# Optimization experiments

Measured on AMD Instinct MI355X. Metric: run time of the kernel, lower is better.

The kernel has to match this reference:

```python
"""Hybrid bidirectional encoder trunk: interleaved chunked gMLP spatial-gating layers and FNet-style grouped Fourier mixing layers, each followed by a dense SwiGLU FFN.

Inputs:  x_prompt (BATCH, SEQ, D_MODEL), x_sample (DEC_BATCH, DEC_SEQ, D_MODEL), plus the shared weights.
Outputs: (y_prompt (BATCH, SEQ, D_MODEL), y_sample (DEC_BATCH, DEC_SEQ, D_MODEL)).
Layer i uses token mixer (i mod 2): 0 -> chunked gMLP spatial gating, 1 -> grouped 2-D Fourier mixing.
"""
import jax, jax.numpy as jnp
from jax import lax

D_MODEL = 4096
BATCH = 8
SEQ = 2048
DEPTH = 2
DEC_BATCH = 2
DEC_SEQ = 4096

N_MIXERS = 2
N_A_LAYERS = (DEPTH + 1) // 2
N_B_LAYERS = DEPTH // 2
CHUNK = 128
D_U = D_MODEL
A_HEADS = 32
A_HEAD_DIM = D_U // A_HEADS
B_GROUPS = 8
B_GROUP_DIM = D_MODEL // B_GROUPS
D_FF = -(-8 * D_MODEL // (3 * 256)) * 256
EPS = 1e-6


def rmsnorm(x, g):
    xf = x.astype(jnp.float32)
    r = lax.rsqrt(jnp.mean(xf * xf, axis=-1, keepdims=True) + EPS)
    return (xf * r * g.astype(jnp.float32)).astype(x.dtype)


def layernorm(x, g, b):
    xf = x.astype(jnp.float32)
    mu = jnp.mean(xf, axis=-1, keepdims=True)
    xc = xf - mu
    r = lax.rsqrt(jnp.mean(xc * xc, axis=-1, keepdims=True) + EPS)
    return (xc * r * g.astype(jnp.float32) + b.astype(jnp.float32)).astype(x.dtype)


def gmlp_mixer(h, w_in, ln_g, ln_b, w_s, b_s, w_out):
    B, S, _ = h.shape
    z = jax.nn.gelu(h @ w_in)
    u, v = jnp.split(z, 2, axis=-1)
    v = layernorm(v, ln_g, ln_b)
    v = v.reshape(B, S // CHUNK, CHUNK, A_HEADS, A_HEAD_DIM)
    s = jnp.einsum('hpq,bcqhd->bcphd', w_s, v) + jnp.transpose(b_s)[None, None, :, :, None]
    s = s.reshape(B, S, D_U)
    return (u * s) @ w_out


def fourier_mixer(h, w_out):
    B, S, D = h.shape
    hf = h.astype(jnp.float32).reshape(B, S, B_GROUPS, B_GROUP_DIM)
    y = jnp.fft.fft2(hf, axes=(1, 3), norm='ortho').real
    y = y.astype(h.dtype).reshape(B, S, D)
    return y @ w_out


def swiglu(h, w_gate, w_up, w_down):
    return (jax.nn.silu(h @ w_gate) * (h @ w_up)) @ w_down


def trunk(x, a_norm_g, a_w_in, a_ln_g, a_ln_b, a_w_s, a_b_s, a_w_out,
          b_norm_g, b_w_out, ffn_norm_g, ffn_w_gate, ffn_w_up, ffn_w_down, final_norm_g):
    for i in range(DEPTH):
        j = i // N_MIXERS
        if i % N_MIXERS == 0:
            x = x + gmlp_mixer(rmsnorm(x, a_norm_g[j]), a_w_in[j], a_ln_g[j], a_ln_b[j],
                               a_w_s[j], a_b_s[j], a_w_out[j])
        else:
            x = x + fourier_mixer(rmsnorm(x, b_norm_g[j]), b_w_out[j])
        x = x + swiglu(rmsnorm(x, ffn_norm_g[i]), ffn_w_gate[i], ffn_w_up[i], ffn_w_down[i])
    return rmsnorm(x, final_norm_g)


def setup_inputs(seed: int = 0) -> dict:
    key = jax.random.key(seed)
    ks = jax.random.split(key, 20)

    def nrm(k, shape, scale):
        return jax.random.normal(k, shape, jnp.float32) * scale

    return {
        "x_prompt": nrm(ks[0], (BATCH, SEQ, D_MODEL), 1.0),
        "x_sample": nrm(ks[1], (DEC_BATCH, DEC_SEQ, D_MODEL), 1.0),
        "a_norm_g": 1.0 + nrm(ks[2], (N_A_LAYERS, D_MODEL), 0.02),
        "a_w_in": nrm(ks[3], (N_A_LAYERS, D_MODEL, 2 * D_U), D_MODEL ** -0.5),
        "a_ln_g": 1.0 + nrm(ks[4], (N_A_LAYERS, D_U), 0.02),
        "a_ln_b": nrm(ks[5], (N_A_LAYERS, D_U), 0.02),
        "a_w_s": nrm(ks[6], (N_A_LAYERS, A_HEADS, CHUNK, CHUNK), CHUNK ** -0.5),
        "a_b_s": 1.0 + nrm(ks[7], (N_A_LAYERS, A_HEADS, CHUNK), 0.02),
        "a_w_out": nrm(ks[8], (N_A_LAYERS, D_U, D_MODEL), D_U ** -0.5),
        "b_norm_g": 1.0 + nrm(ks[9], (N_B_LAYERS, D_MODEL), 0.02),
        "b_w_out": nrm(ks[10], (N_B_LAYERS, D_MODEL, D_MODEL), D_MODEL ** -0.5),
        "ffn_norm_g": 1.0 + nrm(ks[11], (DEPTH, D_MODEL), 0.02),
        "ffn_w_gate": nrm(ks[12], (DEPTH, D_MODEL, D_FF), D_MODEL ** -0.5),
        "ffn_w_up": nrm(ks[13], (DEPTH, D_MODEL, D_FF), D_MODEL ** -0.5),
        "ffn_w_down": nrm(ks[14], (DEPTH, D_FF, D_MODEL), D_FF ** -0.5),
        "final_norm_g": 1.0 + nrm(ks[15], (D_MODEL,), 0.02),
    }


def reference(x_prompt, x_sample, a_norm_g, a_w_in, a_ln_g, a_ln_b, a_w_s, a_b_s, a_w_out,
              b_norm_g, b_w_out, ffn_norm_g, ffn_w_gate, ffn_w_up, ffn_w_down, final_norm_g):
    y_prompt = trunk(x_prompt, a_norm_g, a_w_in, a_ln_g, a_ln_b, a_w_s, a_b_s, a_w_out,
                     b_norm_g, b_w_out, ffn_norm_g, ffn_w_gate, ffn_w_up, ffn_w_down, final_norm_g)
    y_sample = trunk(x_sample, a_norm_g, a_w_in, a_ln_g, a_ln_b, a_w_s, a_b_s, a_w_out,
                     b_norm_g, b_w_out, ffn_norm_g, ffn_w_gate, ffn_w_up, ffn_w_down, final_norm_g)
    return (y_prompt, y_sample)
```

## Files before the change

### kernel.hip

```cpp
#include <hip/hip_runtime.h>
#include <cstdio>
#include <cstdint>

#ifndef MK_N_LAUNCHES
#define MK_N_LAUNCHES 1
#endif

namespace pg8 {
#define PG8_LAS __attribute__((address_space(3)))
typedef unsigned short bf16_t;
typedef short bf16x8 __attribute__((ext_vector_type(8)));
typedef float f32x4 __attribute__((ext_vector_type(4)));
typedef float f32x2 __attribute__((ext_vector_type(2)));
typedef unsigned u32x4 __attribute__((ext_vector_type(4)));
constexpr int BM = 256, BK = 64, HALF = 128, HTB = HALF * BK * 2  , STAGE_BYTES = 8 * HTB, NXCD = 8, WGM = 8;

__host__ __device__ __forceinline__ int lds_byte(int r, int c) { const int st = (r >> 4) * 2 + (c >> 5), rr = r & 15, cc = c & 31, ob = rr * 64 + cc * 2; return st * 1024 + (ob ^ (((ob >> 9) & 1) << 5)); }
__host__ __device__ __forceinline__ void stage_rc(int b, int& R, int& C) { const int st = b / 1024, sb = b % 1024, swz = sb ^ (((sb >> 9) & 1) << 5); R = (st >> 1) * 16 + swz / 64; C = (st & 1) * 32 + (swz % 64) / 2; }
__host__ __device__ __forceinline__ int perm32(int rho) { const int n = rho >> 4, i = rho & 15; return 8 * (i >> 2) + 4 * n + (i & 3); }

struct Unit { int pm, pn, aux; };
struct Gemm { const bf16_t* A; const bf16_t* Bt; int lda, ldb, K; size_t a_aux, b_aux; size_t a_tile, b_tile; int ksA, ksB; };

struct Order {
// ... 63 lines not shown
    }
};
struct EpiRes {
    static constexpr bool PERM = false;
    const float* base0; const float* base1; int split_pm; float* out; int ldc;
    __device__ __forceinline__ void operator()(const f32x4 (&acc)[2][2][4][2], const Unit& u, int wr, int wc, int fr, int fq) const {
        const float* bp = (u.pm < split_pm) ? base0 + (size_t)u.pm * BM * ldc : base1 + (size_t)(u.pm - split_pm) * BM * ldc;
        float* op = out + (size_t)u.pm * BM * ldc;
        const int col0 = u.pn * BM + wc * 32 + 4 * fq;
#pragma unroll
        for (int ai = 0; ai < 2; ++ai)
#pragma unroll
            for (int m = 0; m < 4; ++m) { const size_t off = (size_t)(ai * HALF + wr * 64 + m * 16 + fr) * ldc + col0;
#pragma unroll
                for (int bj = 0; bj < 2; ++bj)
#pragma unroll
                    for (int n = 0; n < 2; ++n) { const f32x4 bs = *(const f32x4*)(bp + off + bj * HALF + n * 16); *(f32x4*)(op + off + bj * HALF + n * 16) = bs + acc[ai][bj][m][n]; }
                asm volatile("" ::: "memory"); }
    }
};
struct FoldGeom { int ntp, tpp, tps, kpp, kps, nbp; };
struct OrderFour {
    int ntile, nwg, G, c; FoldGeom fg;
    __device__ __forceinline__ void init(int ntile_, int ngrp, int G_, int c_, FoldGeom fg_) { ntile = ntile_; nwg = ntile_ * 2 * ngrp; G = G_; c = c_; fg = fg_; }
    __device__ __forceinline__ bool next(int i, Unit& u) const {
        const long L = (long)i * G + c; if (L >= nwg) return false;
        int wgid = (int)L; { const int q = nwg / NXCD, r = nwg % NXCD, xcd = wgid % NXCD, off = wgid / NXCD; wgid = (xcd < r ? xcd * (q + 1) : r * (q + 1) + (xcd - r) * q) + off; }
        const int per = ntile * 2; u.aux = wgid / per; const int w = wgid - u.aux * per, ft = w >> 1;
        const bool ho = (ft < fg.ntp) ? ((ft % fg.tpp) >= (fg.tpp + 1) / 2) : (((ft - fg.ntp) % fg.tps) >= (fg.tps + 1) / 2);
        u.pm = (w & 1) + (ho ? 2 : 0); u.pn = ft; return true;
    }
};
struct EpiFourA {
    static constexpr bool PERM = true;
    bf16_t* T; FoldGeom fg;
    __device__ __forceinline__ void operator()(const f32x4 (&acc)[2][2][4][2], const Unit& u, int wr, int wc, int fr, int fq) const {
        const int ft = u.pn; int KP, tt; size_t tb;
        if (ft < fg.ntp) { const int b = ft / fg.tpp; tt = ft - b * fg.tpp; KP = fg.kpp; tb = (size_t)b * 4096 * fg.kpp; }
        else { const int b = (ft - fg.ntp) / fg.tps; tt = (ft - fg.ntp) - b * fg.tps; KP = fg.kps; tb = (size_t)fg.nbp * 4096 * fg.kpp + (size_t)b * 4096 * fg.kps; }
        const int j0 = tt * BM + wc * 32 + 8 * fq, r0 = u.pm * BM + wr * 64 + fr;
        bf16_t* base = T + tb + j0;
#pragma unroll
        for (int ai = 0; ai < 2; ++ai)
#pragma unroll
            for (int m = 0; m < 4; ++m) { const int k2 = (r0 + ai * HALF + m * 16) & 511;
                bf16_t* p = base + (size_t)(u.aux * 512 + k2) * (size_t)KP;
#pragma unroll
                for (int bj = 0; bj < 2; ++bj) *(u32x4*)(p + bj * HALF) = pack8(acc[ai][bj][m][0], acc[ai][bj][m][1]); }
    }
};

template <class Epi, class Sched = Order, bool ALIGN_EPI = true>
__device__ __forceinline__ void gemm_phase(PG8_LAS unsigned char* lds, const Gemm g, const Sched& S, const Epi& E) {
    const int tid = threadIdx.x, wid = __builtin_amdgcn_readfirstlane(tid >> 6), lane = tid & 63, wr = wid >> 2, wc = wid & 3, fr = lane & 15, fq = lane >> 4;
    const int K = g.K, nt = K / BK;
    unsigned voffA[2], voffB[2];
#pragma unroll
    for (int i = 0; i < 2; ++i) { int R, C; stage_rc(tid * 16 + i * 8192, R, C); const int Rb = Epi::PERM ? ((R & ~31) + perm32(R & 31)) : R;
        voffA[i] = (unsigned)(R * g.lda + C) * 2u; voffB[i] = (unsigned)(Rb * g.ldb + C) * 2u; }
    const size_t ksA = (size_t)g.ksA, ksB = (size_t)g.ksB;
    const size_t hsA = (size_t)HALF * g.lda * 2, hsB = (size_t)HALF * g.ldb * 2;
    const unsigned ldsw = (unsigned)wid * 1024u;
    const int aoff = lds_byte(wr * 64 + fr, fq * 8), boff = lds_byte(wc * 32 + fr, fq * 8);
#define PG8_SA(b, h) (((b) * 2 + (h)) * HTB)
#define PG8_SB(b, h) ((4 + (b) * 2 + (h)) * HTB)
#define PG8_STAGE(bufoff, gbase, voff) do { _Pragma("unroll") for (int _i = 0; _i < 2; ++_i) \
        __builtin_amdgcn_global_load_lds((const unsigned*)((const char*)(gbase) + (voff)[_i]), (PG8_LAS unsigned*)(lds + (bufoff) + ldsw + _i * 8192), 16, 0, 0); } while (0)
#define PG8_LDA(dst, b, h) do { _Pragma("unroll") for (int m = 0; m < 4; ++m) _Pragma("unroll") for (int k = 0; k < 2; ++k) dst[m][k] = *(const PG8_LAS bf16x8*)(lds + PG8_SA(b, h) + aoff + m * 2048 + k * 1024); } while (0)
#define PG8_LDB(dst, b, h) do { _Pragma("unroll") for (int n = 0; n < 2; ++n) _Pragma("unroll") for (int k = 0; k < 2; ++k) dst[n][k] = *(const PG8_LAS bf16x8*)(lds + PG8_SB(b, h) + boff + n * 2048 + k * 1024); } while (0)
#define PG8_MMA(ai, bj, At, Bt) do { __builtin_amdgcn_s_setprio(1); _Pragma("unroll") for (int m = 0; m < 4; ++m) _Pragma("unroll") for (int n = 0; n < 2; ++n) _Pragma("unroll") for (int k = 0; k < 2; ++k) \
        acc[ai][bj][m][n] = __builtin_amdgcn_mfma_f32_16x16x32_bf16(Bt[n][k], At[m][k], acc[ai][bj][m][n], 0, 0, 0); __builtin_amdgcn_s_setprio(0); } while (0)
#define PG8_WAIT_V(n) asm volatile("s_waitcnt vmcnt(" #n ")" ::: "memory")
#define PG8_WAIT_L(n) asm volatile("s_waitcnt lgkmcnt(" #n ")" ::: "memory")
#define PG8_BAR __builtin_amdgcn_s_barrier()
#define PG8_SCHED __builtin_amdgcn_sched_barrier(0)
#define PG8_APTR(u) ((const char*)g.A + ((size_t)(u).pm * g.a_tile + (size_t)(u).aux * g.a_aux) * 2)
#define PG8_BPTR(u) ((const char*)g.Bt + ((size_t)(u).pn * g.b_tile + (size_t)(u).aux * g.b_aux) * 2)
    Unit cur, nxt; int ui = 0;
    if (!S.next(0, cur)) return;
    f32x4 acc[2][2][4][2];
#pragma unroll
    for (int a = 0; a < 2; ++a)
#pragma unroll
        for (int b = 0; b < 2; ++b)
#pragma unroll
            for (int m = 0; m < 4; ++m)
#pragma unroll
                for (int n = 0; n < 2; ++n) acc[a][b][m][n] = (f32x4){0.f, 0.f, 0.f, 0.f};
    bf16x8 At[4][2], B0[2][2], B1[2][2];
    const char* cA = PG8_APTR(cur); const char* cB = PG8_BPTR(cur);
    PG8_STAGE(PG8_SB(0, 0), cB, voffB); PG8_STAGE(PG8_SB(0, 1), cB + hsB, voffB); PG8_STAGE(PG8_SA(0, 0), cA, voffA); PG8_STAGE(PG8_SA(0, 1), cA + hsA, voffA);
    if (wr == 1) PG8_BAR;
    PG8_WAIT_V(2); PG8_BAR;
    PG8_STAGE(PG8_SB(1, 0), cB + ksB, voffB); PG8_STAGE(PG8_SA(1, 0), cA + ksA, voffA); PG8_STAGE(PG8_SB(1, 1), cB + hsB + ksB, voffB);
    PG8_WAIT_V(6); PG8_BAR;
    for (;;) {
        const bool has_next = S.next(ui + 1, nxt);
        const char* nA = has_next ? PG8_APTR(nxt) : cA; const char* nB = has_next ? PG8_BPTR(nxt) : cB;
        for (int t = 0; t < nt; t += 2) {
            const bool last = (t == nt - 2);
            const char* a1 = cA + (size_t)(t + 1) * ksA;
            const char* a2 = last ? nA : cA + (size_t)(t + 2) * ksA; const char* b2 = last ? nB : cB + (size_t)(t + 2) * ksB;
            const char* a3 = a2 + ksA; const char* b3 = b2 + ksB;
            PG8_LDB(B0, 0, 0); PG8_LDB(B1, 0, 1); PG8_SCHED; PG8_LDA(At, 0, 0); PG8_STAGE(PG8_SA(1, 1), a1 + hsA, voffA);
            PG8_WAIT_V(8); PG8_WAIT_L(0); PG8_BAR; PG8_MMA(0, 0, At, B0); PG8_MMA(0, 1, At, B1); PG8_BAR; PG8_SCHED;
            PG8_LDA(At, 0, 1); PG8_STAGE(PG8_SB(0, 0), b2, voffB); PG8_STAGE(PG8_SB(0, 1), b2 + hsB, voffB); PG8_STAGE(PG8_SA(0, 0), a2, voffA);
            PG8_WAIT_V(8); PG8_WAIT_L(0); PG8_BAR; PG8_MMA(1, 0, At, B0); PG8_MMA(1, 1, At, B1); PG8_BAR; PG8_SCHED;
            PG8_LDB(B0, 1, 0); PG8_LDB(B1, 1, 1); PG8_SCHED; PG8_LDA(At, 1, 0); PG8_STAGE(PG8_SA(0, 1), a2 + hsA, voffA);
            PG8_WAIT_V(8); PG8_WAIT_L(0); PG8_BAR; PG8_MMA(0, 0, At, B0); PG8_MMA(0, 1, At, B1); PG8_BAR; PG8_SCHED;
            PG8_LDA(At, 1, 1); PG8_STAGE(PG8_SB(1, 0), b3, voffB); PG8_STAGE(PG8_SB(1, 1), b3 + hsB, voffB); PG8_STAGE(PG8_SA(1, 0), a3, voffA);
            PG8_WAIT_V(8); PG8_WAIT_L(0); PG8_BAR; PG8_MMA(1, 0, At, B0); PG8_MMA(1, 1, At, B1); PG8_BAR; PG8_SCHED;
        }
        if constexpr (ALIGN_EPI) { if (wr == 0) PG8_BAR; }
        E(acc, cur, wr, wc, fr, fq);
        if (!has_next) break;
#pragma unroll
        for (int a = 0; a < 2; ++a)
#pragma unroll
            for (int b = 0; b < 2; ++b)
#pragma unroll
                for (int m = 0; m < 4; ++m)
#pragma unroll
                    for (int n = 0; n < 2; ++n) acc[a][b][m][n] = (f32x4){0.f, 0.f, 0.f, 0.f};
        cur = nxt; cA = nA; cB = nB; ++ui;
        if constexpr (ALIGN_EPI) { if (wr == 1) PG8_BAR; }
    }
    PG8_WAIT_V(0);
    if constexpr (!ALIGN_EPI) { if (wr == 0) PG8_BAR; }
    PG8_BAR;
#undef PG8_SA
#undef PG8_SB
#undef PG8_STAGE
#undef PG8_LDA
#undef PG8_LDB
#undef PG8_MMA
#undef PG8_WAIT_V
#undef PG8_WAIT_L
#undef PG8_BAR
#undef PG8_SCHED
#undef PG8_APTR
#undef PG8_BPTR
}
}

constexpr int NWAVES = 8;
constexpr int DM = 4096, DFF = 11008, NB_P = 8, S_P = 2048, NB_S = 2, S_S = 4096;
constexpr int M_P = NB_P * S_P, M_S = NB_S * S_S, MT = M_P + M_S;
constexpr int NHEAD = 32, CHUNK = 128, HD = 128, NGRP = 8, GD = 512;
constexpr float EPS = 1e-6f;
constexpr int KP_P = S_P + 256, KP_S = S_S + 256;
constexpr int FT_P = KP_P / 256, FT_S = KP_S / 256, NFT = NB_P * FT_P + NB_S * FT_S;
constexpr int N_PHASES = 15;
constexpr int N_LAUNCHES = MK_N_LAUNCHES;
static_assert(N_LAUNCHES == 1 || N_LAUNCHES == N_PHASES, "MK_N_LAUNCHES must be 1 or 15");

constexpr size_t MiB = 1u << 20;
constexpr size_t WS_CTL = 0, CTL_ZERO_BYTES = 1 * MiB;
constexpr size_t WS_WIN = 1 * MiB;
constexpr size_t WS_WOA = WS_WIN + (size_t)2 * DM * DM * 2;
constexpr size_t WS_WOB = WS_WOA + (size_t)DM * DM * 2;
constexpr size_t WS_WGU = WS_WOB + (size_t)DM * DM * 2;
constexpr size_t WGU_BYTES = (size_t)2 * DFF * DM * 2;
constexpr size_t WS_WD = WS_WGU + 2 * WGU_BYTES;
constexpr size_t WD_BYTES = (size_t)DM * DFF * 2;
constexpr size_t WS_WSB = WS_WD + 2 * WD_BYTES;
constexpr size_t WS_D512 = WS_WSB + 1 * MiB;
constexpr size_t WS_ADP = WS_D512 + 1 * MiB;
constexpr size_t WS_ADS = WS_ADP + (size_t)S_P * 2 * S_P * 2;
constexpr size_t WS_XN = WS_ADS + (size_t)S_S * 2 * S_S * 2;
constexpr size_t WS_BIG = WS_XN + (size_t)MT * DM * 2;
constexpr size_t BIG_T_OFF = 256 * MiB;
static_assert((size_t)NFT * 256 * DM * 2 <= BIG_T_OFF && BIG_T_OFF + ((size_t)NB_P * KP_P + (size_t)NB_S * KP_S) * DM * 2 <= (size_t)MT * DFF * 2, "fold + T inside BIG");
constexpr size_t WS_END = WS_BIG + (size_t)MT * DFF * 2;
static_assert(WS_WSB % 256 == 0 && WS_XN % 256 == 0 && WS_BIG % 256 == 0, "alignment");
constexpr int CW_TMO = 0;
constexpr int CW_BAR = 4096;

constexpr int RING_OFF = 0, RING_BYTES = 131072;
constexpr int LDSCTL_OFF = RING_BYTES, MISC_OFF = LDSCTL_OFF + 320;
constexpr int LDS_BYTES = 147456;

#define GAS __attribute__((address_space(1)))
#define LAS __attribute__((address_space(3)))
typedef unsigned short bf16;
typedef unsigned v4u __attribute__((ext_vector_type(4)));
typedef unsigned v2u __attribute__((ext_vector_type(2)));
typedef float f32x4 __attribute__((ext_vector_type(4)));
typedef short bf16x8 __attribute__((ext_vector_type(8)));
typedef GAS unsigned gu32;
#define RLX_AGENT __ATOMIC_RELAXED, __HIP_MEMORY_SCOPE_AGENT
__device__ __forceinline__ unsigned pk2(float lo, float hi) { return pg8::cvt_pk_bf16(lo, hi); }
__device__ __forceinline__ float bf_lo(unsigned w) { return __uint_as_float(w << 16); }
__device__ __forceinline__ float bf_hi(unsigned w) { return __uint_as_float(w & 0xffff0000u); }

#define XB_TMO      128
#define XB_XCNT(j)  (256  + 64 * (j))
#define XB_XSUB(j)  (1280 + 64 * (j))
#define XB_XGEN(j)  (2304 + 64 * (j))
#define XB_TOP      3328
#define XB_TOPGEN   3392
#define XCD_BAR_WORDS 3456
#define XB_SPIN_CAP (1u << 18)

__device__ __forceinline__ unsigned xb_ld(unsigned* p)              { return __hip_atomic_load(p, __ATOMIC_RELAXED, __HIP_MEMORY_SCOPE_AGENT); }
__device__ __forceinline__ unsigned xb_add(unsigned* p, unsigned v) { return __hip_atomic_fetch_add(p, v, __ATOMIC_RELAXED, __HIP_MEMORY_SCOPE_AGENT); }
__device__ __forceinline__ unsigned xb_xcc_id() { return (unsigned)__builtin_amdgcn_s_getreg((3 << 11) | 20) & 0xFu; }
#define XB_SPIN(cond, bar) do { unsigned _sp = 0; while (cond) { __builtin_amdgcn_s_sleep(1); \
    if ((++_sp & 255u) == 0u) { if (xb_ld(&(bar)[XB_TMO])) break; if (_sp > XB_SPIN_CAP) { atomicAdd(&(bar)[XB_TMO], 1u); break; } } } } while (0)

struct XcdBarrier {
    unsigned* bar; unsigned x;
    volatile LAS unsigned* st;
};
__device__ __forceinline__ XcdBarrier xcd_barrier_post(unsigned* bar, volatile LAS unsigned* st) {
    XcdBarrier b; b.bar = bar; b.x = xb_xcc_id(); b.st = st;
    if (threadIdx.x == 0) (void)xb_add(&bar[XB_XCNT(b.x)], 1u);
    return b;
}
__device__ __forceinline__ void xcd_barrier_complete(unsigned* bar, unsigned x, unsigned& nloc, unsigned& nx) {
    const unsigned G = gridDim.x * gridDim.y * gridDim.z;
    unsigned sum, cnt, mine, sp = 0u;
    for (;;) {
        sum = 0u; cnt = 0u; mine = 0u;
#pragma unroll
        for (unsigned j = 0; j < 16; ++j) { const unsigned c = xb_ld(&bar[XB_XCNT(j)]); sum += c; cnt += (c > 0u) ? 1u : 0u; mine = (j == x) ? c : mine; }
        if (sum == G) break;
        __builtin_amdgcn_s_sleep(1);
        if ((++sp & 255u) == 0u) { if (xb_ld(&bar[XB_TMO])) break; if (sp > XB_SPIN_CAP) { atomicAdd(&bar[XB_TMO], 1u); break; } }
    }
    nloc = mine > 0u ? mine : 1u; nx = cnt > 0u ? cnt : 1u;
}
__device__ __forceinline__ void xcd_barrier(const XcdBarrier& b) {
    asm volatile("s_waitcnt vmcnt(0)" ::: "memory");
    __syncthreads();
    if (threadIdx.x == 0) {
        unsigned* bar = b.bar;
        __builtin_amdgcn_s_waitcnt(0);
        unsigned nloc = b.st[0], nx = b.st[1];
        if (nloc == 0u) { xcd_barrier_complete(bar, b.x, nloc, nx); b.st[0] = nloc; b.st[1] = nx; }
        const unsigned old = xb_add(&bar[XB_XSUB(b.x)], 1u);
        const unsigned gen = old / nloc;
        if (old + 1u == (gen + 1u) * nloc) {
            __builtin_amdgcn_fence(__ATOMIC_RELEASE, "agent");
            asm volatile("s_waitcnt vmcnt(0)" ::: "memory");
            const unsigned og = xb_add(&bar[XB_TOP], 1u);
            const unsigned tg = og / nx;
            if (og + 1u == (tg + 1u) * nx) xb_add(&bar[XB_TOPGEN], 1u);
            else XB_SPIN(xb_ld(&bar[XB_TOPGEN]) == tg, bar);
            __builtin_amdgcn_fence(__ATOMIC_ACQUIRE, "agent");
            xb_add(&bar[XB_XGEN(b.x)], 1u);
            asm volatile("s_waitcnt vmcnt(0)" ::: "memory");
        } else {
            XB_SPIN(xb_ld(&bar[XB_XGEN(b.x)]) == gen, bar);
            __builtin_amdgcn_fence(__ATOMIC_ACQUIRE, "agent");
            asm volatile("s_waitcnt vmcnt(0)" ::: "memory");
        }
    }
    __syncthreads();
}

struct Args { const float* in[16]; float* out; unsigned char* ws; int ph_lo, ph_hi; };
struct Frame {
    LAS unsigned char* lds;
    int tid, lane, wave, vcu, G;
};
__device__ __forceinline__ float wave_sum(float v) {
#pragma unroll
    for (int o = 1; o < 64; o <<= 1) v += __shfl_xor(v, o);
    return v;
}

__device__ __forceinline__ void p0_transpose_item(const float* W, int K, int N, bf16* WT, int mode, LAS float* scr, int item, int lane) {
    const int nblk = N / 32, kb = item / nblk, nb = item - kb * nblk, k0 = 64 * kb, n0 = 32 * nb;
#pragma unroll 8
    for (int i = 0; i < 32; ++i) { const int kk = 2 * i + (lane >> 5); scr[kk * 33 + (lane & 31)] = W[(size_t)(k0 + kk) * N + n0 + (lane & 31)]; }
    asm volatile("s_waitcnt lgkmcnt(0)" ::: "memory");
    const int c = lane & 7;
    const int drow0 = (mode == 0) ? n0 : ((n0 >> 7) * 256 + (n0 & 127) + (mode == 2 ? 128 : 0));
#pragma unroll
    for (int j = 0; j < 4; ++j) { const int n = (lane >> 3) + 8 * j; const LAS float* s = scr + (8 * c) * 33 + n;
        v4u o; o.x = pk2(s[0 * 33], s[1 * 33]); o.y = pk2(s[2 * 33], s[3 * 33]); o.z = pk2(s[4 * 33], s[5 * 33]); o.w = pk2(s[6 * 33], s[7 * 33]);
        { const int dr = drow0 + n; *(v4u*)(WT + ((size_t)(dr >> 8) * (K >> 6) + (k0 >> 6)) * 16384 + (size_t)(dr & 255) * 64 + 8 * c) = o; } }
    asm volatile("s_waitcnt lgkmcnt(0)" ::: "memory");
}

template <bool OUT_F32>
__device__ __forceinline__ void rmsnorm_rows(const Frame& F, const float* src0, const float* src1, int split_row, const float* g, bf16* outb, float* outf) {
    const int gw = F.vcu * NWAVES + F.wave, NGW = F.G * NWAVES;
    for (int m = gw; m < MT; m += NGW) {
        const float* xrow = (m < split_row) ? src0 + (size_t)m * DM : src1 + (size_t)(m - split_row) * DM;
        const f32x4* xr = (const f32x4*)xrow + F.lane;
        f32x4 v[16]; float s = 0.f;
#pragma unroll
        for (int j = 0; j < 16; ++j) { v[j] = xr[64 * j]; s += (v[j].x * v[j].x + v[j].y * v[j].y) + (v[j].z * v[j].z + v[j].w * v[j].w); }
        const float r = 1.0f / sqrtf(wave_sum(s) * (1.0f / DM) + EPS);
        const f32x4* gr = (const f32x4*)g + F.lane;
        if (OUT_F32) { f32x4* o = (f32x4*)(outf + (size_t)m * DM) + F.lane;
#pragma unroll
            for (int j = 0; j < 16; ++j) { const f32x4 gg = gr[64 * j]; o[64 * j] = v[j] * r * gg; } }
        else { v2u* o = (v2u*)(outb + (size_t)m * DM) + F.lane;
#pragma unroll
            for (int j = 0; j < 16; ++j) { const f32x4 gg = gr[64 * j]; const f32x4 y = v[j] * r * gg; v2u w; w.x = pk2(y.x, y.y); w.y = pk2(y.z, y.w); o[64 * j] = w; } }
    }
}

__device__ __forceinline__ void p0_prologue(const Frame& F, const Args& a) {
    unsigned char* ws = a.ws;
    LAS float* scr = (LAS float*)(F.lds + RING_OFF + F.wave * 16384);
    const int gw = F.vcu * NWAVES + F.wave, NGW = F.G * NWAVES;
    constexpr int I_IN = (DM / 64) * (2 * DM / 32), I_O = (DM / 64) * (DM / 32), I_GU = (DM / 64) * (DFF / 32), I_D = (DFF / 64) * (DM / 32);
    constexpr int NITEMS = I_IN + 2 * I_O + 4 * I_GU + 2 * I_D;
    for (int it = gw; it < NITEMS; it += NGW) {
        int r = it;
        if (r < I_IN) { p0_transpose_item(a.in[3], DM, 2 * DM, (bf16*)(ws + WS_WIN), 0, scr, r, F.lane); continue; } r -= I_IN;
        if (r < I_O) { p0_transpose_item(a.in[8], DM, DM, (bf16*)(ws + WS_WOA), 0, scr, r, F.lane); continue; } r -= I_O;
        if (r < I_O) { p0_transpose_item(a.in[10], DM, DM, (bf16*)(ws + WS_WOB), 0, scr, r, F.lane); continue; } r -= I_O;
        if (r < 4 * I_GU) { const int q = r / I_GU, l = q >> 1, up = q & 1; r -= q * I_GU;
            p0_transpose_item(a.in[up ? 13 : 12] + (size_t)l * DM * DFF, DM, DFF, (bf16*)(ws + WS_WGU + (size_t)l * WGU_BYTES), 1 + up, scr, r, F.lane); continue; } r -= 4 * I_GU;
        { const int l = r / I_D; r -= l * I_D; p0_transpose_item(a.in[14] + (size_t)l * DFF * DM, DFF, DM, (bf16*)(ws + WS_WD + (size_t)l * WD_BYTES), 0, scr, r, F.lane); }
    }
    const int gt = (F.vcu * NWAVES + F.wave) * 64 + F.lane, NGT = F.G * NWAVES * 64;
    for (int i = gt; i < NHEAD * CHUNK * CHUNK / 8; i += NGT) { const f32x4 x0 = ((const f32x4*)a.in[6])[2 * i], x1 = ((const f32x4*)a.in[6])[2 * i + 1];
        v4u o; o.x = pk2(x0.x, x0.y); o.y = pk2(x0.z, x0.w); o.z = pk2(x1.x, x1.y); o.w = pk2(x1.z, x1.w); ((v4u*)(ws + WS_WSB))[i] = o; }
    for (int i = gt; i < 1024 * 512 / 8; i += NGT) { const int r = i >> 6, c0 = (i & 63) * 8, k2 = r & 511, cs = r >> 9; float v[8];
#pragma unroll
        for (int j = 0; j < 8; ++j) { const int idx = (k2 * (c0 + j)) & 511; float sn, cn; sincospif((float)idx * (2.0f / 512.0f), &sn, &cn); v[j] = cs ? sn : cn; }
        v4u o; o.x = pk2(v[0], v[1]); o.y = pk2(v[2], v[3]); o.z = pk2(v[4], v[5]); o.w = pk2(v[6], v[7]); ((v4u*)(ws + WS_D512))[i] = o; }
#pragma unroll
    for (int which = 0; which < 2; ++which) {
        const int S = which ? S_S : S_P, KP = S + 256, kp8 = KP / 8; bf16* AD = (bf16*)(ws + (which ? WS_ADS : WS_ADP)); const float inv = 2.0f / (float)S;
        for (int i = gt; i < S * kp8; i += NGT) { const int k1 = i / kp8, k0 = (i - k1 * kp8) * 8; float v[8];
#pragma unroll
            for (int j = 0; j < 8; ++j) { const int k = k0 + j; int sidx; bool is_cos, zero = false;
                if (k <= S / 2) { sidx = k; is_cos = true; } else if (k < S / 2 + 256) { sidx = 0; is_cos = true; zero = true; } else { sidx = k - (S / 2 + 256) + 1; is_cos = false; zero = sidx > S / 2 - 1; }
                const int idx = (k1 * sidx) & (S - 1); float sn, cn; sincospif((float)idx * inv, &sn, &cn); v[j] = zero ? 0.0f : (is_cos ? cn : -sn); }
            v4u o; o.x = pk2(v[0], v[1]); o.y = pk2(v[2], v[3]); o.z = pk2(v[4], v[5]); o.w = pk2(v[6], v[7]);
            *(v4u*)(AD + (size_t)k1 * KP + k0) = o; }
    }
    rmsnorm_rows<false>(F, a.in[0], a.in[1], M_P, a.in[2], (bf16*)(ws + WS_XN), nullptr);
}

__device__ __forceinline__ void gate_phase(const Frame& F, const Args& a) {
    const bf16* Z = (const bf16*)(a.ws + WS_BIG); bf16* Gout = (bf16*)(a.ws + WS_XN); const bf16* WSB = (const bf16*)(a.ws + WS_WSB);
    const float* ln_g = a.in[4]; const float* ln_b = a.in[5]; const float* b_s = a.in[7];
    LAS float* st = (LAS float*)(F.lds + RING_OFF);
    LAS bf16* Vt = (LAS bf16*)(F.lds + RING_OFF + 4096);
    constexpr int VP = 136;
    const int t = F.tid, lane = F.lane, w = F.wave, fr = lane & 15, fq = lane >> 4;
    for (int unit = F.vcu; unit < (MT / CHUNK) * 4; unit += F.G) {
        const int chunk = unit >> 2, hg = unit & 3, r0 = chunk * CHUNK;
        for (int rr = 0; rr < 16; ++rr) { const int q = 16 * w + rr;
            const v4u* vr = (const v4u*)(Z + (size_t)(r0 + q) * (2 * DM) + DM) + lane; v4u raw[8]; float s = 0.f;
#pragma unroll
            for (int j = 0; j < 8; ++j) { raw[j] = vr[64 * j]; s += (bf_lo(raw[j].x) + bf_hi(raw[j].x)) + (bf_lo(raw[j].y) + bf_hi(raw[j].y)) + (bf_lo(raw[j].z) + bf_hi(raw[j].z)) + (bf_lo(raw[j].w) + bf_hi(raw[j].w)); }
            const float mean = wave_sum(s) * (1.0f / DM); float s2 = 0.f;
#pragma unroll
            for (int j = 0; j < 8; ++j) {
#pragma unroll
                for (int e = 0; e < 4; ++e) { const float d0 = bf_lo(raw[j][e]) - mean, d1 = bf_hi(raw[j][e]) - mean; s2 += d0 * d0 + d1 * d1; } }
            const float rstd = 1.0f / sqrtf(wave_sum(s2) * (1.0f / DM) + EPS);
            if (lane == 0) { st[2 * q] = mean; st[2 * q + 1] = rstd; } }
        __syncthreads();
        for (int hh = 0; hh < 8; ++hh) { const int h = hg * 8 + hh;
            { const int q = t >> 2, cs = (t & 3) * 32; const float mean = st[2 * q], rstd = st[2 * q + 1];
              const v4u* src = (const v4u*)(Z + (size_t)(r0 + q) * (2 * DM) + DM + h * HD + cs);
              const f32x4* gp = (const f32x4*)(ln_g + h * HD + cs); const f32x4* bp = (const f32x4*)(ln_b + h * HD + cs);
#pragma unroll
              for (int i = 0; i < 4; ++i) { const v4u raw = src[i]; const f32x4 g0 = gp[2 * i], g1 = gp[2 * i + 1], b0 = bp[2 * i], b1 = bp[2 * i + 1];
                  float y[8];
                  y[0] = (bf_lo(raw.x) - mean) * rstd * g0.x + b0.x; y[1] = (bf_hi(raw.x) - mean) * rstd * g0.y + b0.y; y[2] = (bf_lo(raw.y) - mean) * rstd * g0.z + b0.z; y[3] = (bf_hi(raw.y) - mean) * rstd * g0.w + b0.w;
                  y[4] = (bf_lo(raw.z) - mean) * rstd * g1.x + b1.x; y[5] = (bf_hi(raw.z) - mean) * rstd * g1.y + b1.y; y[6] = (bf_lo(raw.w) - mean) * rstd * g1.z + b1.z; y[7] = (bf_hi(raw.w) - mean) * rstd * g1.w + b1.w;
#pragma unroll
                  for (int e = 0; e < 8; e += 2) { const unsigned pk = pk2(y[e], y[e + 1]); Vt[(cs + 8 * i + e) * VP + q] = (bf16)(pk & 0xffffu); Vt[(cs + 8 * i + e + 1) * VP + q] = (bf16)(pk >> 16); } } }
            __syncthreads();
            const int p = 16 * w + fr;
            bf16x8 af[4];
#pragma unroll
            for (int ks = 0; ks < 4; ++ks) af[ks] = *(const bf16x8*)(WSB + ((size_t)h * CHUNK + p) * CHUNK + 32 * ks + 8 * fq);
            const float bias = b_s[h * CHUNK + p];
#pragma unroll
            for (int ct = 0; ct < 8; ++ct) { f32x4 acc = (f32x4){0.f, 0.f, 0.f, 0.f};
#pragma unroll
                for (int ks = 0; ks < 4; ++ks) { const bf16x8 bfr = *(const LAS bf16x8*)(Vt + (16 * ct + fr) * VP + 32 * ks + 8 * fq); acc = __builtin_amdgcn_mfma_f32_16x16x32_bf16(bfr, af[ks], acc, 0, 0, 0); }
                const int c = 16 * ct + 4 * fq;
                const v2u uu = *(const v2u*)(Z + (size_t)(r0 + p) * (2 * DM) + h * HD + c);
                v2u o; o.x = pk2(bf_lo(uu.x) * (acc[0] + bias), bf_hi(uu.x) * (acc[1] + bias)); o.y = pk2(bf_lo(uu.y) * (acc[2] + bias), bf_hi(uu.y) * (acc[3] + bias));
                *(v2u*)(Gout + (size_t)(r0 + p) * DM + h * HD + c) = o; }
            __syncthreads();
        }
    }
}

__device__ __forceinline__ void fold_norm_phase(const Frame& F, const float* x, const float* g, bf16* FOLD) {
    const int gw = F.vcu * NWAVES + F.wave, NGW = F.G * NWAVES;
    constexpr int IT_P = S_P / 2 + 1, IT_S = S_S / 2 + 1, NIT = NB_P * IT_P + NB_S * IT_S;
    const f32x4* gr = (const f32x4*)g + F.lane;
    for (int it = gw; it < NIT; it += NGW) {
        int b, s, S, KP; size_t tok0, frow0;
        if (it < NB_P * IT_P) { b = it / IT_P; s = it - b * IT_P; S = S_P; KP = KP_P; tok0 = (size_t)b * S_P; frow0 = (size_t)b * KP_P; }
        else { const int r = it - NB_P * IT_P; b = r / IT_S; s = r - b * IT_S; S = S_S; KP = KP_S; tok0 = (size_t)M_P + (size_t)b * S_S; frow0 = (size_t)NB_P * KP_P + (size_t)b * KP_S; }
        const bool single = (s == 0) || (s == S / 2);
        const f32x4* xa = (const f32x4*)(x + (tok0 + s) * DM) + F.lane; const f32x4* xb = (const f32x4*)(x + (tok0 + (single ? s : S - s)) * DM) + F.lane;
        f32x4 va[16], vb[16]; float sa = 0.f, sb = 0.f;
#pragma unroll
        for (int j = 0; j < 16; ++j) { va[j] = xa[64 * j]; vb[j] = xb[64 * j]; sa += (va[j].x * va[j].x + va[j].y * va[j].y) + (va[j].z * va[j].z + va[j].w * va[j].w); sb += (vb[j].x * vb[j].x + vb[j].y * vb[j].y) + (vb[j].z * vb[j].z + vb[j].w * vb[j].w); }
        const float ra = 1.0f / sqrtf(wave_sum(sa) * (1.0f / DM) + EPS), rb = single ? 0.0f : 1.0f / sqrtf(wave_sum(sb) * (1.0f / DM) + EPS);
        v2u* oe = (v2u*)(FOLD + (frow0 + s) * DM) + F.lane; v2u* oo = (v2u*)(FOLD + (frow0 + S / 2 + 256 + (s - 1)) * DM) + F.lane;
#pragma unroll
        for (int j = 0; j < 16; ++j) { const f32x4 gg = gr[64 * j]; const f32x4 ya = va[j] * ra * gg, yb = vb[j] * rb * gg; const f32x4 he = ya + yb, ho = ya - yb;
            v2u w; w.x = pk2(he.x, he.y); w.y = pk2(he.z, he.w); oe[64 * j] = w;
            if (!single) { v2u q; q.x = pk2(ho.x, ho.y); q.y = pk2(ho.z, ho.w); oo[64 * j] = q; } }
    }
    for (int it = gw; it < (NB_P + NB_S) * 256; it += NGW) { const int bb = it >> 8, k = it & 255; int S; size_t frow0;
        if (bb < NB_P) { S = S_P; frow0 = (size_t)bb * KP_P; } else { S = S_S; frow0 = (size_t)NB_P * KP_P + (size_t)(bb - NB_P) * KP_S; }
        const size_t row = frow0 + (k < 255 ? (size_t)(S / 2 + 1 + k) : (size_t)(S + 255));
        v2u* o = (v2u*)(FOLD + row * DM) + F.lane; v2u z; z.x = 0u; z.y = 0u;
#pragma unroll
        for (int j = 0; j < 16; ++j) o[64 * j] = z; }
}

__global__ void __launch_bounds__(NWAVES * 64, 2) mega_fwd(Args args) {
    extern __shared__ __attribute__((aligned(16))) unsigned char lds_raw[];
    Frame F;
    F.lds = (LAS unsigned char*)lds_raw;
    F.tid = threadIdx.x; F.lane = F.tid & 63; F.wave = __builtin_amdgcn_readfirstlane(F.tid >> 6);
    F.G = gridDim.x; { const int bx = blockIdx.x; F.vcu = (F.G % 8 == 0) ? (bx % 8) * (F.G / 8) + bx / 8 : bx; }
    unsigned char* ws = args.ws;
    gu32* ctl = (gu32*)(ws + WS_CTL);
    volatile LAS unsigned* MISC = (volatile LAS unsigned*)(F.lds + MISC_OFF);
    for (int u = F.tid; u < (LDS_BYTES - LDSCTL_OFF) / 4; u += NWAVES * 64) ((LAS unsigned*)(F.lds + LDSCTL_OFF))[u] = 0u;
    __syncthreads();
    XcdBarrier bar; bar.bar = (unsigned*)(ctl + CW_BAR); bar.x = 0; bar.st = nullptr;
    if (N_LAUNCHES == 1) bar = xcd_barrier_post((unsigned*)(ctl + CW_BAR), MISC + 8);
    const int lo = args.ph_lo, hi = args.ph_hi;
#define IN(k) (lo <= (k) && (k) < hi)
#define SEAM(k) do { if (IN(k) && IN((k) + 1)) xcd_barrier(bar); } while (0)
    LAS unsigned char* ring = F.lds + RING_OFF;
    const int bx = (int)blockIdx.x;
    bf16* XN = (bf16*)(ws + WS_XN); bf16* BIG = (bf16*)(ws + WS_BIG);
    const float* xp = args.in[0]; const float* xs = args.in[1];

    if (IN(0)) { p0_prologue(F, args); } SEAM(0);
    if (IN(1)) { pg8::Gemm g{XN, (const bf16*)(ws + WS_WIN), DM, 64, DM, 0, 0, (size_t)256 * DM, (size_t)256 * DM, 128, 32768}; pg8::Order S; S.init(MT / 256, 2 * DM / 256, 1, F.G, bx);
        pg8::EpiGelu E{BIG, 2 * DM}; pg8::gemm_phase<pg8::EpiGelu>(ring, g, S, E); } SEAM(1);
    if (IN(2)) { gate_phase(F, args); } SEAM(2);
    if (IN(3)) { pg8::Gemm g{XN, (const bf16*)(ws + WS_WOA), DM, 64, DM, 0, 0, (size_t)256 * DM, (size_t)256 * DM, 128, 32768}; pg8::Order S; S.init(MT / 256, DM / 256, 1, F.G, bx);
        pg8::EpiRes E{xp, xs, M_P / 256, args.out, DM}; pg8::gemm_phase<pg8::EpiRes>(ring, g, S, E); } SEAM(3);
    if (IN(4)) { rmsnorm_rows<false>(F, args.out, args.out, MT, args.in[11], XN, nullptr); } SEAM(4);
    if (IN(5)) { pg8::Gemm g{XN, (const bf16*)(ws + WS_WGU), DM, 64, DM, 0, 0, (size_t)256 * DM, (size_t)256 * DM, 128, 32768}; pg8::Order S; S.init(MT / 256, 2 * DFF / 256, 1, F.G, bx);
        pg8::EpiSwiglu E{BIG, DFF}; pg8::gemm_phase<pg8::EpiSwiglu>(ring, g, S, E); } SEAM(5);
    if (IN(6)) { pg8::Gemm g{BIG, (const bf16*)(ws + WS_WD), DFF, 64, DFF, 0, 0, (size_t)256 * DFF, (size_t)256 * DFF, 128, 32768}; pg8::Order S; S.init(MT / 256, DM / 256, 1, F.G, bx);
        pg8::EpiRes E{args.out, args.out, 1 << 30, args.out, DM}; pg8::gemm_phase<pg8::EpiRes>(ring, g, S, E); } SEAM(6);
    bf16* FOLD = BIG; bf16* TB = (bf16*)(ws + WS_BIG + BIG_T_OFF);
    const pg8::FoldGeom fgeo{NB_P * FT_P, FT_P, FT_S, KP_P, KP_S, NB_P};
    if (IN(7)) { fold_norm_phase(F, args.out, args.in[9], FOLD); } SEAM(7);
    if (IN(8)) { pg8::Gemm g{(const bf16*)(ws + WS_D512), FOLD, GD, DM, GD, 0, (size_t)GD, (size_t)256 * GD, (size_t)256 * DM, 128, 128}; pg8::OrderFour S; S.init(NFT, NGRP, F.G, bx, fgeo);
        pg8::EpiFourA E{TB, fgeo}; pg8::gemm_phase<pg8::EpiFourA, pg8::OrderFour>(ring, g, S, E); } SEAM(8);
    if (IN(9)) {
        { pg8::Gemm g{(const bf16*)(ws + WS_ADP), TB, KP_P, KP_P, KP_P, 0, (size_t)DM * KP_P, (size_t)256 * KP_P, (size_t)256 * KP_P, 128, 128}; pg8::Order S; S.init(S_P / 256, DM / 256, NB_P, F.G, bx);
          pg8::EpiScale E{XN, DM, 0.0009765625f  , S_P}; pg8::gemm_phase<pg8::EpiScale>(ring, g, S, E); }
        { pg8::Gemm g{(const bf16*)(ws + WS_ADS), TB + (size_t)NB_P * DM * KP_P, KP_S, KP_S, KP_S, 0, (size_t)DM * KP_S, (size_t)256 * KP_S, (size_t)256 * KP_S, 128, 128}; pg8::Order S; S.init(S_S / 256, DM / 256, NB_S, F.G, bx);
          pg8::EpiScale E{XN + (size_t)M_P * DM, DM, 0.00069053396600248784f  , S_S}; pg8::gemm_phase<pg8::EpiScale>(ring, g, S, E); }
    } SEAM(9);
    if (IN(10)) { pg8::Gemm g{XN, (const bf16*)(ws + WS_WOB), DM, 64, DM, 0, 0, (size_t)256 * DM, (size_t)256 * DM, 128, 32768}; pg8::Order S; S.init(MT / 256, DM / 256, 1, F.G, bx);
        pg8::EpiRes E{args.out, args.out, 1 << 30, args.out, DM}; pg8::gemm_phase<pg8::EpiRes>(ring, g, S, E); } SEAM(10);
    if (IN(11)) { rmsnorm_rows<false>(F, args.out, args.out, MT, args.in[11] + DM, XN, nullptr); } SEAM(11);
    if (IN(12)) { pg8::Gemm g{XN, (const bf16*)(ws + WS_WGU + WGU_BYTES), DM, 64, DM, 0, 0, (size_t)256 * DM, (size_t)256 * DM, 128, 32768}; pg8::Order S; S.init(MT / 256, 2 * DFF / 256, 1, F.G, bx);
        pg8::EpiSwiglu E{BIG, DFF}; pg8::gemm_phase<pg8::EpiSwiglu>(ring, g, S, E); } SEAM(12);
    if (IN(13)) { pg8::Gemm g{BIG, (const bf16*)(ws + WS_WD + WD_BYTES), DFF, 64, DFF, 0, 0, (size_t)256 * DFF, (size_t)256 * DFF, 128, 32768}; pg8::Order S; S.init(MT / 256, DM / 256, 1, F.G, bx);
        pg8::EpiRes E{args.out, args.out, 1 << 30, args.out, DM}; pg8::gemm_phase<pg8::EpiRes>(ring, g, S, E); } SEAM(13);
    if (IN(14)) {
        rmsnorm_rows<true>(F, args.out, args.out, MT, args.in[15], nullptr, args.out);
        if (N_LAUNCHES == 1 && __hip_atomic_load((unsigned*)(ctl + CW_BAR) + XB_TMO, RLX_AGENT) != 0u) {
            const int gw = F.vcu * NWAVES + F.wave, NGW = F.G * NWAVES; const float q = __builtin_nanf("");
            for (int m = gw; m < MT; m += NGW) { f32x4* o = (f32x4*)(args.out + (size_t)m * DM) + F.lane;
#pragma unroll
                for (int j = 0; j < 16; ++j) o[64 * j] = (f32x4){q, q, q, q}; } }
    }
#undef IN
#undef SEAM
}

extern "C" void kernel_launch(void* const* d_in, const int* in_sizes, int n_in, void* d_out, int out_size, void* d_ws, size_t ws_size, hipStream_t stream) {
    static int grid = 0;
    if (grid == 0) {
        if (n_in != 16 || in_sizes[0] != M_P * DM || in_sizes[1] != M_S * DM || out_size != MT * DM || ws_size < WS_END) {
            fprintf(stderr, "kernel_launch: unexpected shapes (n_in %d, out %d, ws %zu, need %zu); nothing launched\n", n_in, out_size, ws_size, (size_t)WS_END); grid = -1; return; }
        int dev = 0, cus = 0, per_cu = 0;
        if (hipGetDevice(&dev) != hipSuccess || hipDeviceGetAttribute(&cus, hipDeviceAttributeMultiprocessorCount, dev) != hipSuccess) { grid = -1; return; }
        if (hipFuncSetAttribute((const void*)mega_fwd, hipFuncAttributeMaxDynamicSharedMemorySize, LDS_BYTES) != hipSuccess) { fprintf(stderr, "kernel_launch: hipFuncSetAttribute failed\n"); grid = -1; return; }
        if (hipOccupancyMaxActiveBlocksPerMultiprocessor(&per_cu, (const void*)mega_fwd, NWAVES * 64, LDS_BYTES) != hipSuccess || per_cu < 1)
            fprintf(stderr, "kernel_launch: note: occupancy query reports %d workgroups per CU\n", per_cu);
        (void)hipGetLastError();
        grid = cus;
    }
    if (grid < 0) return;
    if (hipMemsetAsync((char*)d_ws + WS_CTL, 0, CTL_ZERO_BYTES, stream) != hipSuccess) return;
    Args a{};
    for (int i = 0; i < 16; ++i) a.in[i] = (const float*)d_in[i];
    a.out = (float*)d_out; a.ws = (unsigned char*)d_ws;
    for (int li = 0; li < N_LAUNCHES; ++li) {
        a.ph_lo = (N_LAUNCHES == 1) ? 0 : li; a.ph_hi = (N_LAUNCHES == 1) ? N_PHASES : li + 1;
        hipLaunchKernelGGL(mega_fwd, dim3(grid), dim3(NWAVES * 64), LDS_BYTES, stream, a);
        const hipError_t le = hipPeekAtLastError();
        if (le != hipSuccess) { fprintf(stderr, "kernel_launch: launch %d failed: %s\n", li, hipGetErrorName(le)); break; }
    }
}
```

Baseline: 14.83 ms.

## Precompute layernorm row stats globally, double-buffer gate phase, widen weight transpose

The per-row layernorm mean and rstd for the gMLP gate are no longer recomputed inside each of the four head-group units per chunk. A separate grid-wide stats pass writes them to the control region, followed by an extra grid barrier. The gate loop now double-buffers the transposed V tile in LDS, prefetches the next head's rows and hoists the u loads, so each head needs one barrier instead of two. The weight-transpose prologue now handles 64-column items, using vectorized f32x4 loads and bf16 LDS staging. The cost is an extra grid barrier, and multi-launch mode is dropped.

```diff
diff --git a/kernel.hip b/kernel.hip
--- a/kernel.hip
+++ b/kernel.hip
@@ -239,7 +239,7 @@
 constexpr int FT_P = KP_P / 256, FT_S = KP_S / 256, NFT = NB_P * FT_P + NB_S * FT_S;
 constexpr int N_PHASES = 15;
 constexpr int N_LAUNCHES = MK_N_LAUNCHES;
-static_assert(N_LAUNCHES == 1 || N_LAUNCHES == N_PHASES, "MK_N_LAUNCHES must be 1 or 15");
+static_assert(N_LAUNCHES == 1, "one launch only (phase 2 carries a grid barrier of its own)");
 
 constexpr size_t MiB = 1u << 20;
 constexpr size_t WS_CTL = 0, CTL_ZERO_BYTES = 1 * MiB;
@@ -262,6 +262,8 @@
 static_assert(WS_WSB % 256 == 0 && WS_XN % 256 == 0 && WS_BIG % 256 == 0, "alignment");
 constexpr int CW_TMO = 0;
 constexpr int CW_BAR = 4096;
+constexpr int CW_STATS = 16384;
+static_assert((size_t)(CW_STATS + 2 * MT) * 4 <= CTL_ZERO_BYTES, "control region");
 
 constexpr int RING_OFF = 0, RING_BYTES = 131072;
 constexpr int LDSCTL_OFF = RING_BYTES, MISC_OFF = LDSCTL_OFF + 320;
@@ -357,17 +359,23 @@
     return v;
 }
 
-__device__ __forceinline__ void p0_transpose_item(const float* W, int K, int N, bf16* WT, int mode, LAS float* scr, int item, int lane) {
-    const int nblk = N / 32, kb = item / nblk, nb = item - kb * nblk, k0 = 64 * kb, n0 = 32 * nb;
-#pragma unroll 8
-    for (int i = 0; i < 32; ++i) { const int kk = 2 * i + (lane >> 5); scr[kk * 33 + (lane & 31)] = W[(size_t)(k0 + kk) * N + n0 + (lane & 31)]; }
+__device__ __forceinline__ void p0_transpose_item(const float* W, int K, int N, bf16* WT, int mode, LAS bf16* scr, int item, int lane) {
+    const int nblk = N / 64, kb = item / nblk, nb = item - kb * nblk, k0 = 64 * kb, n0 = 64 * nb;
+    const int nq = lane & 15, kp = lane >> 4;
+    const float* src = W + (size_t)(k0 + 2 * kp) * N + n0 + 4 * nq;
+    f32x4 a[8], b[8];
+#pragma unroll
+    for (int j = 0; j < 8; ++j) { a[j] = *(const f32x4*)(src + (size_t)(8 * j) * N); b[j] = *(const f32x4*)(src + (size_t)(8 * j + 1) * N); }
+#pragma unroll
+    for (int j = 0; j < 8; ++j) {
+#pragma unroll
+        for (int i = 0; i < 4; ++i) *(LAS unsigned*)(scr + (4 * nq + i) * 72 + 8 * j + 2 * kp) = pk2(a[j][i], b[j][i]); }
     asm volatile("s_waitcnt lgkmcnt(0)" ::: "memory");
-    const int c = lane & 7;
+    const int c = lane & 7, nr = lane >> 3;
     const int drow0 = (mode == 0) ? n0 : ((n0 >> 7) * 256 + (n0 & 127) + (mode == 2 ? 128 : 0));
 #pragma unroll
-    for (int j = 0; j < 4; ++j) { const int n = (lane >> 3) + 8 * j; const LAS float* s = scr + (8 * c) * 33 + n;
-        v4u o; o.x = pk2(s[0 * 33], s[1 * 33]); o.y = pk2(s[2 * 33], s[3 * 33]); o.z = pk2(s[4 * 33], s[5 * 33]); o.w = pk2(s[6 * 33], s[7 * 33]);
-        { const int dr = drow0 + n; *(v4u*)(WT + ((size_t)(dr >> 8) * (K >> 6) + (k0 >> 6)) * 16384 + (size_t)(dr & 255) * 64 + 8 * c) = o; } }
+    for (int j = 0; j < 8; ++j) { const int n = nr + 8 * j; const v4u o = *(const LAS v4u*)(scr + n * 72 + 8 * c); const int dr = drow0 + n;
+        *(v4u*)(WT + ((size_t)(dr >> 8) * (K >> 6) + (k0 >> 6)) * 16384 + (size_t)(dr & 255) * 64 + 8 * c) = o; }
     asm volatile("s_waitcnt lgkmcnt(0)" ::: "memory");
 }
 
@@ -393,9 +401,9 @@
 
 __device__ __forceinline__ void p0_prologue(const Frame& F, const Args& a) {
     unsigned char* ws = a.ws;
-    LAS float* scr = (LAS float*)(F.lds + RING_OFF + F.wave * 16384);
+    LAS bf16* scr = (LAS bf16*)(F.lds + RING_OFF + F.wave * 16384);
     const int gw = F.vcu * NWAVES + F.wave, NGW = F.G * NWAVES;
-    constexpr int I_IN = (DM / 64) * (2 * DM / 32), I_O = (DM / 64) * (DM / 32), I_GU = (DM / 64) * (DFF / 32), I_D = (DFF / 64) * (DM / 32);
+    constexpr int I_IN = (DM / 64) * (2 * DM / 64), I_O = (DM / 64) * (DM / 64), I_GU = (DM / 64) * (DFF / 64), I_D = (DFF / 64) * (DM / 64);
     constexpr int NITEMS = I_IN + 2 * I_O + 4 * I_GU + 2 * I_D;
     for (int it = gw; it < NITEMS; it += NGW) {
         int r = it;
@@ -427,54 +435,75 @@
     rmsnorm_rows<false>(F, a.in[0], a.in[1], M_P, a.in[2], (bf16*)(ws + WS_XN), nullptr);
 }
 
+__device__ __forceinline__ void vstats_phase(const Frame& F, const Args& a) {
+    const bf16* Z = (const bf16*)(a.ws + WS_BIG); float* STATS = (float*)(a.ws + WS_CTL) + CW_STATS;
+    const int gw = F.vcu * NWAVES + F.wave, NGW = F.G * NWAVES, lane = F.lane;
+    for (int m0 = gw; m0 < MT; m0 += 2 * NGW) {
+        v4u raw[2][8]; float mean[2], rstd[2];
+#pragma unroll
+        for (int q = 0; q < 2; ++q) { const int m = m0 + q * NGW; const v4u* vr = (const v4u*)(Z + (size_t)(m < MT ? m : m0) * (2 * DM) + DM) + lane;
+#pragma unroll
+            for (int j = 0; j < 8; ++j) raw[q][j] = vr[64 * j]; }
+#pragma unroll
+        for (int q = 0; q < 2; ++q) { float s = 0.f;
+#pragma unroll
+            for (int j = 0; j < 8; ++j) s += (bf_lo(raw[q][j].x) + bf_hi(raw[q][j].x)) + (bf_lo(raw[q][j].y) + bf_hi(raw[q][j].y)) + (bf_lo(raw[q][j].z) + bf_hi(raw[q][j].z)) + (bf_lo(raw[q][j].w) + bf_hi(raw[q][j].w));
+            mean[q] = wave_sum(s) * (1.0f / DM); }
+#pragma unroll
+        for (int q = 0; q < 2; ++q) { float s2 = 0.f;
+#pragma unroll
+            for (int j = 0; j < 8; ++j) {
+#pragma unroll
+                for (int e = 0; e < 4; ++e) { const float d0 = bf_lo(raw[q][j][e]) - mean[q], d1 = bf_hi(raw[q][j][e]) - mean[q]; s2 += d0 * d0 + d1 * d1; } }
+            rstd[q] = 1.0f / sqrtf(wave_sum(s2) * (1.0f / DM) + EPS); }
+#pragma unroll
+        for (int q = 0; q < 2; ++q) { const int m = m0 + q * NGW; if (m < MT && lane == 0) { STATS[2 * m] = mean[q]; STATS[2 * m + 1] = rstd[q]; } }
+    }
+}
 __device__ __forceinline__ void gate_phase(const Frame& F, const Args& a) {
     const bf16* Z = (const bf16*)(a.ws + WS_BIG); bf16* Gout = (bf16*)(a.ws + WS_XN); const bf16* WSB = (const bf16*)(a.ws + WS_WSB);
+    const float* STATS = (const float*)(a.ws + WS_CTL) + CW_STATS;
     const float* ln_g = a.in[4]; const float* ln_b = a.in[5]; const float* b_s = a.in[7];
-    LAS float* st = (LAS float*)(F.lds + RING_OFF);
-    LAS bf16* Vt = (LAS bf16*)(F.lds + RING_OFF + 4096);
-    constexpr int VP = 136;
+    constexpr int VP = 136, VT_BYTES = 128 * VP * 2;
     const int t = F.tid, lane = F.lane, w = F.wave, fr = lane & 15, fq = lane >> 4;
+    const int q = t >> 2, cs = (t & 3) * 32, p = 16 * w + fr;
     for (int unit = F.vcu; unit < (MT / CHUNK) * 4; unit += F.G) {
         const int chunk = unit >> 2, hg = unit & 3, r0 = chunk * CHUNK;
-        for (int rr = 0; rr < 16; ++rr) { const int q = 16 * w + rr;
-            const v4u* vr = (const v4u*)(Z + (size_t)(r0 + q) * (2 * DM) + DM) + lane; v4u raw[8]; float s = 0.f;
-#pragma unroll
-            for (int j = 0; j < 8; ++j) { raw[j] = vr[64 * j]; s += (bf_lo(raw[j].x) + bf_hi(raw[j].x)) + (bf_lo(raw[j].y) + bf_hi(raw[j].y)) + (bf_lo(raw[j].z) + bf_hi(raw[j].z)) + (bf_lo(raw[j].w) + bf_hi(raw[j].w)); }
-            const float mean = wave_sum(s) * (1.0f / DM); float s2 = 0.f;
-#pragma unroll
-            for (int j = 0; j < 8; ++j) {
-#pragma unroll
-                for (int e = 0; e < 4; ++e) { const float d0 = bf_lo(raw[j][e]) - mean, d1 = bf_hi(raw[j][e]) - mean; s2 += d0 * d0 + d1 * d1; } }
-            const float rstd = 1.0f / sqrtf(wave_sum(s2) * (1.0f / DM) + EPS);
-            if (lane == 0) { st[2 * q] = mean; st[2 * q + 1] = rstd; } }
+        const float mean = STATS[2 * (r0 + q)], rstd = STATS[2 * (r0 + q) + 1];
+        v4u raw[4];
+        { const v4u* src = (const v4u*)(Z + (size_t)(r0 + q) * (2 * DM) + DM + (hg * 8) * HD + cs);
+#pragma unroll
+          for (int i = 0; i < 4; ++i) raw[i] = src[i]; }
+#pragma unroll
+        for (int hh = 0; hh < 8; ++hh) { const int h = hg * 8 + hh;
+            LAS bf16* Vt = (LAS bf16*)(F.lds + RING_OFF + (hh & 1) * VT_BYTES);
+            { const f32x4* gp = (const f32x4*)(ln_g + h * HD + cs); const f32x4* bp = (const f32x4*)(ln_b + h * HD + cs);
+#pragma unroll
+              for (int i = 0; i < 4; ++i) { const v4u rw = raw[i]; const f32x4 g0 = gp[2 * i], g1 = gp[2 * i + 1], b0 = bp[2 * i], b1 = bp[2 * i + 1];
+                  float y[8];
+                  y[0] = (bf_lo(rw.x) - mean) * rstd * g0.x + b0.x; y[1] = (bf_hi(rw.x) - mean) * rstd * g0.y + b0.y; y[2] = (bf_lo(rw.y) - mean) * rstd * g0.z + b0.z; y[3] = (bf_hi(rw.y) - mean) * rstd * g0.w + b0.w;
+                  y[4] = (bf_lo(rw.z) - mean) * rstd * g1.x + b1.x; y[5] = (bf_hi(rw.z) - mean) * rstd * g1.y + b1.y; y[6] = (bf_lo(rw.w) - mean) * rstd * g1.z + b1.z; y[7] = (bf_hi(rw.w) - mean) * rstd * g1.w + b1.w;
+#pragma unroll
+                  for (int e = 0; e < 8; e += 2) { const unsigned pk = pk2(y[e], y[e + 1]); Vt[(cs + 8 * i + e) * VP + q] = (bf16)(pk & 0xffffu); Vt[(cs + 8 * i + e + 1) * VP + q] = (bf16)(pk >> 16); } } }
+            if (hh < 7) { const v4u* src = (const v4u*)(Z + (size_t)(r0 + q) * (2 * DM) + DM + (h + 1) * HD + cs);
+#pragma unroll
+                for (int i = 0; i < 4; ++i) raw[i] = src[i]; }
+            bf16x8 af[4];
+#pragma unroll
+            for (int ks = 0; ks < 4; ++ks) af[ks] = *(const bf16x8*)(WSB + ((size_t)h * CHUNK + p) * CHUNK + 32 * ks + 8 * fq);
+            v2u uu[8];
+#pragma unroll
+            for (int ct = 0; ct < 8; ++ct) uu[ct] = *(const v2u*)(Z + (size_t)(r0 + p) * (2 * DM) + h * HD + 16 * ct + 4 * fq);
+            const float bias = b_s[h * CHUNK + p];
+            __syncthreads();
+#pragma unroll
+            for (int ct = 0; ct < 8; ++ct) { f32x4 acc = (f32x4){0.f, 0.f, 0.f, 0.f};
+#pragma unroll
+                for (int ks = 0; ks < 4; ++ks) { const bf16x8 bfr = *(const LAS bf16x8*)(Vt + (16 * ct + fr) * VP + 32 * ks + 8 * fq); acc = __builtin_amdgcn_mfma_f32_16x16x32_bf16(bfr, af[ks], acc, 0, 0, 0); }
+                v2u o; o.x = pk2(bf_lo(uu[ct].x) * (acc[0] + bias), bf_hi(uu[ct].x) * (acc[1] + bias)); o.y = pk2(bf_lo(uu[ct].y) * (acc[2] + bias), bf_hi(uu[ct].y) * (acc[3] + bias));
+                *(v2u*)(Gout + (size_t)(r0 + p) * DM + h * HD + 16 * ct + 4 * fq) = o; }
+        }
         __syncthreads();
-        for (int hh = 0; hh < 8; ++hh) { const int h = hg * 8 + hh;
-            { const int q = t >> 2, cs = (t & 3) * 32; const float mean = st[2 * q], rstd = st[2 * q + 1];
-              const v4u* src = (const v4u*)(Z + (size_t)(r0 + q) * (2 * DM) + DM + h * HD + cs);
-              const f32x4* gp = (const f32x4*)(ln_g + h * HD + cs); const f32x4* bp = (const f32x4*)(ln_b + h * HD + cs);
-#pragma unroll
-              for (int i = 0; i < 4; ++i) { const v4u raw = src[i]; const f32x4 g0 = gp[2 * i], g1 = gp[2 * i + 1], b0 = bp[2 * i], b1 = bp[2 * i + 1];
-                  float y[8];
-                  y[0] = (bf_lo(raw.x) - mean) * rstd * g0.x + b0.x; y[1] = (bf_hi(raw.x) - mean) * rstd * g0.y + b0.y; y[2] = (bf_lo(raw.y) - mean) * rstd * g0.z + b0.z; y[3] = (bf_hi(raw.y) - mean) * rstd * g0.w + b0.w;
-                  y[4] = (bf_lo(raw.z) - mean) * rstd * g1.x + b1.x; y[5] = (bf_hi(raw.z) - mean) * rstd * g1.y + b1.y; y[6] = (bf_lo(raw.w) - mean) * rstd * g1.z + b1.z; y[7] = (bf_hi(raw.w) - mean) * rstd * g1.w + b1.w;
-#pragma unroll
-                  for (int e = 0; e < 8; e += 2) { const unsigned pk = pk2(y[e], y[e + 1]); Vt[(cs + 8 * i + e) * VP + q] = (bf16)(pk & 0xffffu); Vt[(cs + 8 * i + e + 1) * VP + q] = (bf16)(pk >> 16); } } }
-            __syncthreads();
-            const int p = 16 * w + fr;
-            bf16x8 af[4];
-#pragma unroll
-            for (int ks = 0; ks < 4; ++ks) af[ks] = *(const bf16x8*)(WSB + ((size_t)h * CHUNK + p) * CHUNK + 32 * ks + 8 * fq);
-            const float bias = b_s[h * CHUNK + p];
-#pragma unroll
-            for (int ct = 0; ct < 8; ++ct) { f32x4 acc = (f32x4){0.f, 0.f, 0.f, 0.f};
-#pragma unroll
-                for (int ks = 0; ks < 4; ++ks) { const bf16x8 bfr = *(const LAS bf16x8*)(Vt + (16 * ct + fr) * VP + 32 * ks + 8 * fq); acc = __builtin_amdgcn_mfma_f32_16x16x32_bf16(bfr, af[ks], acc, 0, 0, 0); }
-                const int c = 16 * ct + 4 * fq;
-                const v2u uu = *(const v2u*)(Z + (size_t)(r0 + p) * (2 * DM) + h * HD + c);
-                v2u o; o.x = pk2(bf_lo(uu.x) * (acc[0] + bias), bf_hi(uu.x) * (acc[1] + bias)); o.y = pk2(bf_lo(uu.y) * (acc[2] + bias), bf_hi(uu.y) * (acc[3] + bias));
-                *(v2u*)(Gout + (size_t)(r0 + p) * DM + h * HD + c) = o; }
-            __syncthreads();
-        }
     }
 }
 
@@ -530,7 +559,7 @@
     if (IN(0)) { p0_prologue(F, args); } SEAM(0);
     if (IN(1)) { pg8::Gemm g{XN, (const bf16*)(ws + WS_WIN), DM, 64, DM, 0, 0, (size_t)256 * DM, (size_t)256 * DM, 128, 32768}; pg8::Order S; S.init(MT / 256, 2 * DM / 256, 1, F.G, bx);
         pg8::EpiGelu E{BIG, 2 * DM}; pg8::gemm_phase<pg8::EpiGelu>(ring, g, S, E); } SEAM(1);
-    if (IN(2)) { gate_phase(F, args); } SEAM(2);
+    if (IN(2)) { vstats_phase(F, args); xcd_barrier(bar); gate_phase(F, args); } SEAM(2);
     if (IN(3)) { pg8::Gemm g{XN, (const bf16*)(ws + WS_WOA), DM, 64, DM, 0, 0, (size_t)256 * DM, (size_t)256 * DM, 128, 32768}; pg8::Order S; S.init(MT / 256, DM / 256, 1, F.G, bx);
         pg8::EpiRes E{xp, xs, M_P / 256, args.out, DM}; pg8::gemm_phase<pg8::EpiRes>(ring, g, S, E); } SEAM(3);
     if (IN(4)) { rmsnorm_rows<false>(F, args.out, args.out, MT, args.in[11], XN, nullptr); } SEAM(4);
```

Result: no change. 14.81 ms (median of 2 runs) (-0.1%).
